# Kernel tuning notes

Hardware: AMD Instinct MI355X
Metric: run time of the kernel (lower is better)

Reference implementation:

```python
import jax, jax.numpy as jnp
from jax import lax

D_MODEL = 1024
BATCH = 2
SEQ = 8192
DEPTH = 1
DEC_BATCH = 32
DEC_SEQ = 1
PAST_LEN = 8192

HEAD_DIM = 64
HEADS_PER_GROUP = 8
WINDOWS = (128, 512, 2048)
DILATIONS = (1, 4, 16)
N_GROUPS = 3
GROUP_WIDTH = HEADS_PER_GROUP * HEAD_DIM
ATTN_WIDTH = N_GROUPS * GROUP_WIDTH
D_CONV = D_MODEL
CONV_WIDTH = 3
D_FF = 4 * D_MODEL
Q_BLOCK = 128
EPS = 1e-6
NEG = -1e30
IN_WIDTH = 3 * ATTN_WIDTH + 3 * D_CONV + 2 * D_MODEL
SPLIT_POINTS = (ATTN_WIDTH, 2 * ATTN_WIDTH, 3 * ATTN_WIDTH,
                3 * ATTN_WIDTH + D_CONV, 3 * ATTN_WIDTH + 2 * D_CONV,
                3 * ATTN_WIDTH + 3 * D_CONV, 3 * ATTN_WIDTH + 3 * D_CONV + D_MODEL)


def _rms_norm(x, g):
    xf = x.astype(jnp.float32)
    y = xf * lax.rsqrt(jnp.mean(xf * xf, axis=-1, keepdims=True) + EPS)
    return (y * g.astype(jnp.float32)).astype(x.dtype)


def _project(h, w_in):
    b, t, _ = h.shape
    p = jnp.einsum('btd,de->bte', h, w_in)
    q, k, v, c_b, c_c, c_h, g_a, g_c = jnp.split(p, SPLIT_POINTS, axis=-1)
    heads = (b, t, N_GROUPS, HEADS_PER_GROUP, HEAD_DIM)
    return q.reshape(heads), k.reshape(heads), v.reshape(heads), c_b, c_c * c_h, g_a, g_c


def _band_attention(q, k, v, band):
    n, mlen, h, d = q.shape
    nb = -(-mlen // Q_BLOCK)
    pad = nb * Q_BLOCK - mlen
    qb = jnp.pad(q, ((0, 0), (0, pad), (0, 0), (0, 0))).reshape(n, nb, Q_BLOCK, h, d)

    def key_blocks(t):
        tp = jnp.pad(t, ((0, 0), (Q_BLOCK, pad), (0, 0), (0, 0))).reshape(n, nb + 1, Q_BLOCK, h, d)
        return jnp.concatenate([tp[:, :-1], tp[:, 1:]], axis=2)

    kb, vb = key_blocks(k), key_blocks(v)
    s = jnp.einsum('nbqhd,nbkhd->nbhqk', qb, kb, preferred_element_type=jnp.float32) * (d ** -0.5)
    qi = jnp.arange(Q_BLOCK)[:, None]
    ki = jnp.arange(2 * Q_BLOCK)[None, :]
    rel = qi + Q_BLOCK - ki
    kpos = jnp.arange(nb)[:, None, None] * Q_BLOCK - Q_BLOCK + ki
    valid = (rel >= 0) & (rel <= band) & (kpos >= 0)
    s = jnp.where(valid[None, :, None], s, NEG)
    m = jnp.max(s, axis=-1)
    p = jnp.exp(s - m[..., None])
    den = jnp.sum(p, axis=-1)
    o = jnp.einsum('nbhqk,nbkhd->nbqhd', p, vb.astype(jnp.float32))
    o = o / jnp.swapaxes(den, -1, -2)[..., None]
    lse = jnp.swapaxes(m + jnp.log(den), -1, -2)
    o = o.reshape(n, nb * Q_BLOCK, h, d)[:, :mlen]
    lse = lse.reshape(n, nb * Q_BLOCK, h)[:, :mlen]
    return o, lse


def _dilated_prompt(q, k, v, dil, band):
    b, s, h, d = q.shape

    def split(t):
        return t.reshape(b, s // dil, dil, h, d).transpose(0, 2, 1, 3, 4).reshape(b * dil, s // dil, h, d)

    o, lse = _band_attention(split(q), split(k), split(v), band)
    o = o.reshape(b, dil, s // dil, h, d).transpose(0, 2, 1, 3, 4).reshape(b, s, h, d)
    lse = lse.reshape(b, dil, s // dil, h).transpose(0, 2, 1, 3).reshape(b, s, h)
    return o, lse


def _dilated_sample(q, kcat, vcat, n_past, dil, band):
    t = q.shape[1]
    idx = n_past + jnp.arange(t)[:, None] - dil * jnp.arange(band + 1)[None, :]
    valid = idx >= 0
    idx = jnp.maximum(idx, 0)
    kg = kcat[:, idx]
    vg = vcat[:, idx]
    s = jnp.einsum('bthd,btjhd->bthj', q, kg, preferred_element_type=jnp.float32) * (q.shape[-1] ** -0.5)
    s = jnp.where(valid[None, :, None, :], s, NEG)
    m = jnp.max(s, axis=-1)
    p = jnp.exp(s - m[..., None])
    den = jnp.sum(p, axis=-1)
    o = jnp.einsum('bthj,btjhd->bthd', p, vg.astype(jnp.float32)) / den[..., None]
    return o, m + jnp.log(den)


def _merge_groups(outs, lses):
    o = jnp.stack(outs, axis=0)
    alpha = jax.nn.softmax(jnp.stack(lses, axis=0), axis=0)
    a = jnp.sum(alpha[..., None] * o, axis=0)
    b, t = a.shape[:2]
    return a.reshape(b, t, GROUP_WIDTH)


def _causal_conv(u_ext, w):
    t = u_ext.shape[1] - (CONV_WIDTH - 1)
    y = w[0] * u_ext[:, 0:t]
    for j in range(1, CONV_WIDTH):
        y = y + w[j] * u_ext[:, j:j + t]
    return y


def _block_output(x, attn, conv_v, c_b, g_a, g_c, w_attn_o, w_conv_o, w_o,
                  w_ff1, w_ff2, g_mix_post, g_ffn_pre, g_ffn_post):
    a = attn.astype(x.dtype) @ w_attn_o
    c = (c_b * conv_v) @ w_conv_o
    mix = (jax.nn.sigmoid(g_a) * a + jax.nn.sigmoid(g_c) * c) @ w_o
    x = x + _rms_norm(mix, g_mix_post)
    h = _rms_norm(x, g_ffn_pre)
    f = jnp.square(jax.nn.relu(h @ w_ff1)) @ w_ff2
    return x + _rms_norm(f, g_ffn_post)


def setup_inputs(seed: int = 0) -> dict:
    key = jax.random.key(seed)
    ks = jax.random.split(key, 20)
    f32 = jnp.float32
    nrm = lambda k, shape, scale: jax.random.normal(k, shape, f32) * scale
    cache_shape = lambda w: (DEPTH, DEC_BATCH, min(w, PAST_LEN), 2, HEADS_PER_GROUP, HEAD_DIM)
    return {
        "x_prompt": nrm(ks[0], (BATCH, SEQ, D_MODEL), 1.0),
        "x_sample": nrm(ks[1], (DEC_BATCH, DEC_SEQ, D_MODEL), 1.0),
        "cache_kv_w128": nrm(ks[2], cache_shape(WINDOWS[0]), 1.0),
        "cache_kv_w512": nrm(ks[3], cache_shape(WINDOWS[1]), 1.0),
        "cache_kv_w2048": nrm(ks[4], cache_shape(WINDOWS[2]), 1.0),
        "state_conv": nrm(ks[5], (DEPTH, DEC_BATCH, CONV_WIDTH - 1, D_CONV), 1.0),
        "w_in": nrm(ks[6], (DEPTH, D_MODEL, IN_WIDTH), D_MODEL ** -0.5),
        "conv_w": nrm(ks[7], (DEPTH, CONV_WIDTH, D_CONV), CONV_WIDTH ** -0.5),
        "w_attn_o": nrm(ks[8], (DEPTH, GROUP_WIDTH, D_MODEL), GROUP_WIDTH ** -0.5),
        "w_conv_o": nrm(ks[9], (DEPTH, D_CONV, D_MODEL), D_CONV ** -0.5),
        "w_o": nrm(ks[10], (DEPTH, D_MODEL, D_MODEL), D_MODEL ** -0.5),
        "w_ff1": nrm(ks[11], (DEPTH, D_MODEL, D_FF), D_MODEL ** -0.5),
        "w_ff2": nrm(ks[12], (DEPTH, D_FF, D_MODEL), D_FF ** -0.5),
        "g_mix_pre": 1.0 + nrm(ks[13], (DEPTH, D_MODEL), 0.02),
        "g_mix_post": 1.0 + nrm(ks[14], (DEPTH, D_MODEL), 0.02),
        "g_ffn_pre": 1.0 + nrm(ks[15], (DEPTH, D_MODEL), 0.02),
        "g_ffn_post": 1.0 + nrm(ks[16], (DEPTH, D_MODEL), 0.02),
    }


def reference(x_prompt, x_sample, cache_kv_w128, cache_kv_w512, cache_kv_w2048, state_conv,
              w_in, conv_w, w_attn_o, w_conv_o, w_o, w_ff1, w_ff2,
              g_mix_pre, g_mix_post, g_ffn_pre, g_ffn_post):
    caches = (cache_kv_w128, cache_kv_w512, cache_kv_w2048)
    yp, ys = x_prompt, x_sample
    kv_p = [[] for _ in range(N_GROUPS)]
    kv_s = [[] for _ in range(N_GROUPS)]
    conv_p, conv_s = [], []
    for l in range(DEPTH):
        h = _rms_norm(yp, g_mix_pre[l])
        q, k, v, c_b, u, g_a, g_c = _project(h, w_in[l])
        outs, lses = [], []
        for g in range(N_GROUPS):
            o, lse = _dilated_prompt(q[:, :, g], k[:, :, g], v[:, :, g],
                                     DILATIONS[g], WINDOWS[g] // DILATIONS[g])
            outs.append(o)
            lses.append(lse)
            kv = jnp.stack([k[:, :, g], v[:, :, g]], axis=2)
            kv_p[g].append(kv[:, -min(WINDOWS[g], kv.shape[1]):])
        u_ext = jnp.pad(u, ((0, 0), (CONV_WIDTH - 1, 0), (0, 0)))
        conv_v = _causal_conv(u_ext, conv_w[l])
        conv_p.append(u_ext[:, -(CONV_WIDTH - 1):])
        yp = _block_output(yp, _merge_groups(outs, lses), conv_v, c_b, g_a, g_c,
                           w_attn_o[l], w_conv_o[l], w_o[l], w_ff1[l], w_ff2[l],
                           g_mix_post[l], g_ffn_pre[l], g_ffn_post[l])

        h = _rms_norm(ys, g_mix_pre[l])
        q, k, v, c_b, u, g_a, g_c = _project(h, w_in[l])
        outs, lses = [], []
        for g in range(N_GROUPS):
            buf = caches[g][l]
            n_past = buf.shape[1]
            cat = jnp.concatenate([buf, jnp.stack([k[:, :, g], v[:, :, g]], axis=2).astype(buf.dtype)], axis=1)
            o, lse = _dilated_sample(q[:, :, g], cat[:, :, 0], cat[:, :, 1], n_past,
                                     DILATIONS[g], WINDOWS[g] // DILATIONS[g])
            outs.append(o)
            lses.append(lse)
            kv_s[g].append(cat[:, -n_past:])
        u_ext = jnp.concatenate([state_conv[l].astype(u.dtype), u], axis=1)
        conv_v = _causal_conv(u_ext, conv_w[l])
        conv_s.append(u_ext[:, -(CONV_WIDTH - 1):])
        ys = _block_output(ys, _merge_groups(outs, lses), conv_v, c_b, g_a, g_c,
                           w_attn_o[l], w_conv_o[l], w_o[l], w_ff1[l], w_ff2[l],
                           g_mix_post[l], g_ffn_pre[l], g_ffn_post[l])

    kv_w128_prompt = jnp.stack(kv_p[0], axis=0)
    kv_w512_prompt = jnp.stack(kv_p[1], axis=0)
    kv_w2048_prompt = jnp.stack(kv_p[2], axis=0)
    conv_prompt = jnp.stack(conv_p, axis=0)
    kv_w128_sample = jnp.stack(kv_s[0], axis=0)
    kv_w512_sample = jnp.stack(kv_s[1], axis=0)
    kv_w2048_sample = jnp.stack(kv_s[2], axis=0)
    conv_sample = jnp.stack(conv_s, axis=0)
    return (yp, ys, kv_w128_prompt, kv_w512_prompt, kv_w2048_prompt, conv_prompt,
            kv_w128_sample, kv_w512_sample, kv_w2048_sample, conv_sample)
```

## Files before the change

kernel.hip:

```cpp
#include <hip/hip_runtime.h>
#include <hip/hip_cooperative_groups.h>
#include <cstdio>
#include <cstdint>
namespace cg = cooperative_groups;
namespace pg8 {
#define PG8_LAS __attribute__((address_space(3)))
typedef unsigned short bf16_t;
typedef short bf16x8 __attribute__((ext_vector_type(8)));
typedef float f32x4 __attribute__((ext_vector_type(4)));
typedef unsigned u32x4 __attribute__((ext_vector_type(4)));
constexpr int BM = 256, BK = 64, HALF = 128, HTB = HALF * BK * 2  , STAGE_BYTES = 8 * HTB, NXCD = 8, WGM = 8;

__host__ __device__ __forceinline__ int lds_byte(int r, int c) { const int st = (r >> 4) * 2 + (c >> 5), rr = r & 15, cc = c & 31, ob = rr * 64 + cc * 2; return st * 1024 + (ob ^ (((ob >> 9) & 1) << 5)); }
__host__ __device__ __forceinline__ void stage_rc(int b, int& R, int& C) { const int st = b / 1024, sb = b % 1024, swz = sb ^ (((sb >> 9) & 1) << 5); R = (st >> 1) * 16 + swz / 64; C = (st & 1) * 32 + (swz % 64) / 2; }
__host__ __device__ __forceinline__ int perm32(int rho) { const int n = rho >> 4, i = rho & 15; return 8 * (i >> 2) + 4 * n + (i & 3); }

struct Unit { int pm, pn; };
struct Gemm { const bf16_t* A; const bf16_t* Bt; int M, N, K; };

struct StaticOrder {
    int nM, nN, nwg, G, c;
    __host__ __device__ void init(int M, int N, int G_, int c_) { nM = M / BM; nN = N / BM; nwg = nM * nN; G = G_; c = c_; }
    __host__ __device__ bool next(int i, Unit& u) const {
        const long L = (long)i * G + c; if (L >= nwg) return false;
// ... 136 lines not shown
typedef short s16x4 __attribute__((ext_vector_type(4)));

constexpr int NP = 16384, NS = 32, MPAD = 16640, DM = 1024, INW = 9728, DFF = 4096, RQ = 16640, PCW = 5120;
constexpr float EPS = 1e-6f;
constexpr float C2 = 0.125f * 1.4426950408889634f;
constexpr int LDS_BYTES = 131072 + 256;
constexpr int NTHREADS = 512;

constexpr size_t O_YP = 0, O_YS = 16777216, O_KV128P = 16809984, O_KV512P = 17072128, O_KV2048P = 18120704, O_CONVP = 22315008,
                 O_KV128S = 22319104, O_KV512S = 26513408, O_KV2048S = 43290624, O_CONVS = 110399488;

constexpr size_t WS_WIN = 0;
constexpr size_t WS_WAO = WS_WIN + (size_t)INW * DM * 2;
constexpr size_t WS_WCO = WS_WAO + (size_t)DM * 512 * 2;
constexpr size_t WS_WO = WS_WCO + (size_t)DM * DM * 2;
constexpr size_t WS_WF1 = WS_WO + (size_t)DM * DM * 2;
constexpr size_t WS_WF2 = WS_WF1 + (size_t)DFF * DM * 2;
constexpr size_t WS_H = WS_WF2 + (size_t)DFF * DM * 2;
constexpr size_t QKV_SZ = (size_t)24 * RQ * 64 * 2;
constexpr size_t WS_Q = WS_H + (size_t)MPAD * DM * 2;
constexpr size_t WS_K = WS_Q + QKV_SZ, WS_V = WS_K + QKV_SZ;
constexpr size_t WS_HID = WS_Q;
constexpr size_t WS_PC = WS_V + QKV_SZ;
constexpr size_t WS_OG = WS_PC + (size_t)MPAD * PCW * 2;
constexpr size_t WS_LSE = WS_OG + (size_t)3 * NP * 512 * 2;
constexpr size_t WS_ATTN = WS_LSE + (size_t)3 * NP * 8 * 4;
constexpr size_t WS_CV = WS_ATTN + (size_t)MPAD * 512 * 2;
constexpr size_t WS_T = WS_CV + (size_t)MPAD * DM * 2;
constexpr size_t WS_MIXIN = WS_T + (size_t)MPAD * DM * 4;
constexpr size_t WS_MIX = WS_MIXIN + (size_t)MPAD * DM * 2;
constexpr size_t WS_H2 = WS_MIX + (size_t)MPAD * DM * 2;
constexpr size_t WS_F = WS_H2 + (size_t)MPAD * DM * 2;
constexpr size_t WS_SS = WS_F + (size_t)MPAD * DM * 2;
constexpr size_t WS_BAR = WS_SS + (size_t)2 * MPAD * 4;
constexpr size_t WS_SO = WS_BAR + 16384;
constexpr size_t WS_END = WS_SO + (size_t)(768 * 64 + 768) * 4;
static_assert((size_t)MPAD * DFF * 2 <= 3 * QKV_SZ, "hid overlay");

__device__ __forceinline__ unsigned pk_bf16(float lo, float hi) { return pg8::cvt_pk_bf16(lo, hi); }
__device__ __forceinline__ float bf_lo(unsigned w) { return __uint_as_float(w << 16); }
__device__ __forceinline__ float bf_hi(unsigned w) { return __uint_as_float(w & 0xffff0000u); }
__device__ __forceinline__ float bf2f(bf16_t v) { return __uint_as_float((unsigned)v << 16); }
__device__ __forceinline__ float sigm(float x) { return 1.f / (1.f + __expf(-x)); }
__device__ __forceinline__ void unpack8(const u32x4 w, float (&f)[8]) {
    f[0] = bf_lo(w.x); f[1] = bf_hi(w.x); f[2] = bf_lo(w.y); f[3] = bf_hi(w.y); f[4] = bf_lo(w.z); f[5] = bf_hi(w.z); f[6] = bf_lo(w.w); f[7] = bf_hi(w.w);
}
__device__ __forceinline__ u32x4 pack8(const float (&f)[8]) {
    u32x4 w; w.x = pk_bf16(f[0], f[1]); w.y = pk_bf16(f[2], f[3]); w.z = pk_bf16(f[4], f[5]); w.w = pk_bf16(f[6], f[7]); return w;
}
__device__ __forceinline__ float wave_sum(float v) {
#pragma unroll
    for (int o = 1; o < 64; o <<= 1) v += __shfl_xor(v, o);
    return v;
}
__device__ __forceinline__ float wave_max(float v) {
#pragma unroll
    for (int o = 1; o < 64; o <<= 1) v = fmaxf(v, __shfl_xor(v, o));
    return v;
}

struct EpiIn {
    static constexpr bool PERM = true, AFTER_DRAIN = false;
    bf16_t *Q, *PC;
    __device__ __forceinline__ void operator()(const f32x4 (&acc)[2][2][4][2], const pg8::Unit& u, int wr, int wc, int fr, int fq) const {
        const int colt = u.pn * 256, row0 = u.pm * 256 + wr * 64 + fr;
        if (colt < 4608) {
            const int which = colt / 1536, cin = colt - which * 1536;
            bf16_t* base = Q + (size_t)which * (QKV_SZ / 2);
            const int g = cin >> 9, sh = 2 * g;
#pragma unroll
            for (int ai = 0; ai < 2; ++ai)
#pragma unroll
                for (int m = 0; m < 4; ++m) {
                    const int row = row0 + ai * 128 + m * 16;
                    const int rowp = row < NP ? ((row & ~8191) | ((row & ((1 << sh) - 1)) << (13 - sh)) | ((row & 8191) >> sh)) : row;
#pragma unroll
                    for (int bj = 0; bj < 2; ++bj) {
                        const int cgc = cin + bj * 128 + wc * 32 + 8 * fq, h = (cgc >> 6) & 7, d = cgc & 63;
                        const f32x4 v0 = acc[ai][bj][m][0], v1 = acc[ai][bj][m][1];
                        u32x4 w; w.x = pk_bf16(v0[0], v0[1]); w.y = pk_bf16(v0[2], v0[3]); w.z = pk_bf16(v1[0], v1[1]); w.w = pk_bf16(v1[2], v1[3]);
                        *(u32x4*)(base + ((size_t)(g * 8 + h) * RQ + rowp) * 64 + d) = w;
                    }
                }
        } else {
            const int c0 = colt - 4608 + wc * 32 + 8 * fq;
#pragma unroll
            for (int ai = 0; ai < 2; ++ai)
#pragma unroll
                for (int m = 0; m < 4; ++m) {
                    bf16_t* rowp = PC + (size_t)(row0 + ai * 128 + m * 16) * PCW + c0;
#pragma unroll
                    for (int bj = 0; bj < 2; ++bj) {
                        const f32x4 v0 = acc[ai][bj][m][0], v1 = acc[ai][bj][m][1];
                        u32x4 w; w.x = pk_bf16(v0[0], v0[1]); w.y = pk_bf16(v0[2], v0[3]); w.z = pk_bf16(v1[0], v1[1]); w.w = pk_bf16(v1[2], v1[3]);
                        *(u32x4*)(rowp + bj * 128) = w;
                    }
                }
        }
    }
};

struct EpiGateA {
    static constexpr bool PERM = true, AFTER_DRAIN = false;
    const bf16_t* PC; bf16_t* T;
    __device__ __forceinline__ void operator()(const f32x4 (&acc)[2][2][4][2], const pg8::Unit& u, int wr, int wc, int fr, int fq) const {
        const int row0 = u.pm * 256 + wr * 64 + fr, col0 = u.pn * 256 + wc * 32 + 8 * fq;
#pragma unroll
        for (int ai = 0; ai < 2; ++ai)
#pragma unroll
            for (int m = 0; m < 4; ++m) {
                const int row = row0 + ai * 128 + m * 16;
#pragma unroll
                for (int bj = 0; bj < 2; ++bj) {
                    const int col = col0 + bj * 128;
                    float gt[8]; unpack8(*(const u32x4*)(PC + (size_t)row * PCW + 3072 + col), gt);
                    const f32x4 v0 = acc[ai][bj][m][0], v1 = acc[ai][bj][m][1];
                    float o[8];
#pragma unroll
                    for (int j = 0; j < 4; ++j) { o[j] = sigm(gt[j]) * v0[j]; o[4 + j] = sigm(gt[4 + j]) * v1[j]; }
                    *(u32x4*)(T + (size_t)row * DM + col) = pack8(o);
                }
            }
    }
};

struct EpiGateC {
    static constexpr bool PERM = true, AFTER_DRAIN = false;
    const bf16_t* PC; const bf16_t* T; bf16_t* O;
    __device__ __forceinline__ void operator()(const f32x4 (&acc)[2][2][4][2], const pg8::Unit& u, int wr, int wc, int fr, int fq) const {
        const int row0 = u.pm * 256 + wr * 64 + fr, col0 = u.pn * 256 + wc * 32 + 8 * fq;
#pragma unroll
        for (int ai = 0; ai < 2; ++ai)
#pragma unroll
            for (int m = 0; m < 4; ++m) {
                const int row = row0 + ai * 128 + m * 16;
#pragma unroll
                for (int bj = 0; bj < 2; ++bj) {
                    const int col = col0 + bj * 128;
                    float gt[8]; unpack8(*(const u32x4*)(PC + (size_t)row * PCW + 4096 + col), gt);
                    float tt[8]; unpack8(*(const u32x4*)(T + (size_t)row * DM + col), tt);
                    const f32x4 v0 = acc[ai][bj][m][0], v1 = acc[ai][bj][m][1];
                    float o[8];
#pragma unroll
                    for (int j = 0; j < 4; ++j) { o[j] = tt[j] + sigm(gt[j]) * v0[j]; o[4 + j] = tt[4 + j] + sigm(gt[4 + j]) * v1[j]; }
                    *(u32x4*)(O + (size_t)row * DM + col) = pack8(o);
                }
            }
    }
};

struct EpiSS {
    static constexpr bool PERM = true, AFTER_DRAIN = false;
    bf16_t* O; float* ss;
    __device__ __forceinline__ void operator()(const f32x4 (&acc)[2][2][4][2], const pg8::Unit& u, int wr, int wc, int fr, int fq) const {
        const int row0 = u.pm * 256 + wr * 64 + fr, col0 = u.pn * 256 + wc * 32 + 8 * fq;
#pragma unroll
        for (int ai = 0; ai < 2; ++ai)
#pragma unroll
            for (int m = 0; m < 4; ++m) {
                const int row = row0 + ai * 128 + m * 16;
                float s = 0.f;
#pragma unroll
                for (int bj = 0; bj < 2; ++bj) {
                    const f32x4 v0 = acc[ai][bj][m][0], v1 = acc[ai][bj][m][1];
                    u32x4 w; w.x = pk_bf16(v0[0], v0[1]); w.y = pk_bf16(v0[2], v0[3]); w.z = pk_bf16(v1[0], v1[1]); w.w = pk_bf16(v1[2], v1[3]);
                    *(u32x4*)(O + (size_t)row * DM + col0 + bj * 128) = w;
#pragma unroll
                    for (int j = 0; j < 4; ++j) s += v0[j] * v0[j] + v1[j] * v1[j];
                }
                s += __shfl_xor(s, 16); s += __shfl_xor(s, 32);
                if (fq == 0) atomicAdd(ss + row, s);
            }
    }
};

struct EpiRelu2 {
    static constexpr bool PERM = true, AFTER_DRAIN = false;
    bf16_t* O;
    __device__ __forceinline__ void operator()(const f32x4 (&acc)[2][2][4][2], const pg8::Unit& u, int wr, int wc, int fr, int fq) const {
        const int row0 = u.pm * 256 + wr * 64 + fr, col0 = u.pn * 256 + wc * 32 + 8 * fq;
#pragma unroll
        for (int ai = 0; ai < 2; ++ai)
#pragma unroll
            for (int m = 0; m < 4; ++m) {
                bf16_t* rowp = O + (size_t)(row0 + ai * 128 + m * 16) * DFF + col0;
#pragma unroll
                for (int bj = 0; bj < 2; ++bj) {
                    f32x4 v0 = acc[ai][bj][m][0], v1 = acc[ai][bj][m][1];
#pragma unroll
                    for (int j = 0; j < 4; ++j) { const float a = fmaxf(v0[j], 0.f), b = fmaxf(v1[j], 0.f); v0[j] = a * a; v1[j] = b * b; }
                    u32x4 w; w.x = pk_bf16(v0[0], v0[1]); w.y = pk_bf16(v0[2], v0[3]); w.z = pk_bf16(v1[0], v1[1]); w.w = pk_bf16(v1[2], v1[3]);
                    *(u32x4*)(rowp + bj * 128) = w;
                }
            }
    }
};

__device__ __forceinline__ void transpose_item(const float* W, int K, int N, bf16_t* WT, LAS float* scr, int item, int lane) {
    const int nblk = N >> 5, kb = item / nblk, nb = item - kb * nblk, k0 = 64 * kb, n0 = 32 * nb;
#pragma unroll 8
    for (int i = 0; i < 32; ++i) { const int kk = 2 * i + (lane >> 5); scr[kk * 33 + (lane & 31)] = W[(size_t)(k0 + kk) * N + n0 + (lane & 31)]; }
    asm volatile("s_waitcnt lgkmcnt(0)" ::: "memory");
    const int c = lane & 7;
#pragma unroll
    for (int j = 0; j < 4; ++j) {
        const int n = (lane >> 3) + 8 * j; const LAS float* s = scr + (8 * c) * 33 + n;
        u32x4 o; o.x = pk_bf16(s[0 * 33], s[1 * 33]); o.y = pk_bf16(s[2 * 33], s[3 * 33]); o.z = pk_bf16(s[4 * 33], s[5 * 33]); o.w = pk_bf16(s[6 * 33], s[7 * 33]);
        *(u32x4*)(WT + (size_t)(n0 + n) * K + k0 + 8 * c) = o;
    }
    asm volatile("s_waitcnt lgkmcnt(0)" ::: "memory");
}

__device__ __forceinline__ void rms_row_bf16(const float* xrow, const float* g, bf16_t* orow, int lane) {
    const f32x4* xr = (const f32x4*)xrow + lane; f32x4 v[4]; float s = 0.f;
#pragma unroll
    for (int j = 0; j < 4; ++j) { v[j] = xr[64 * j]; s += (v[j].x * v[j].x + v[j].y * v[j].y) + (v[j].z * v[j].z + v[j].w * v[j].w); }
    const float rs = rsqrtf(wave_sum(s) * (1.f / DM) + EPS);
#pragma unroll
    for (int j = 0; j < 4; ++j) {
        const f32x4 gg = ((const f32x4*)g)[lane + 64 * j];
        u32x2 o; o.x = pk_bf16(v[j].x * rs * gg.x, v[j].y * rs * gg.y); o.y = pk_bf16(v[j].z * rs * gg.z, v[j].w * rs * gg.w);
        ((u32x2*)orow)[lane + 64 * j] = o;
    }
}

__device__ __forceinline__ void shift_copy(const float* src, float* dst, int L, size_t gtid, size_t gthreads) {
    const size_t per_b = (size_t)L * 256, total = 32 * per_b, valid = (size_t)(L - 1) * 256;
    const f32x4* s4 = (const f32x4*)src; f32x4* d4 = (f32x4*)dst;
#pragma unroll 4
    for (size_t i = gtid; i < total; i += gthreads) {
        const size_t rem = i & (per_b - 1);
        if (rem < valid) { const f32x4 v = __builtin_nontemporal_load(s4 + i + 256); __builtin_nontemporal_store(v, d4 + i); }
    }
}

__device__ __forceinline__ s16x4 vtr(const LAS unsigned char* p) {
    typedef short v4i16_t __attribute__((ext_vector_type(4)));
    return __builtin_bit_cast(s16x4, __builtin_amdgcn_ds_read_tr16_b64_v4i16((LAS v4i16_t*)p));
}
__device__ __forceinline__ int crow(int r, int hi) { return (r & 3) + 8 * (r >> 2) + 4 * hi; }

__device__ __forceinline__ void attn_prompt_task(int task, const bf16_t* Qb, const bf16_t* Kb, const bf16_t* Vb, bf16_t* OG, float* LSE, LAS unsigned char* wl, int lane) {
    const int gh = task >> 9, blk = task & 511, g = gh >> 3, h = gh & 7, sh = 2 * g;
    const int R0 = blk << 5, b = R0 >> 13, off = R0 & 8191, lrb = 13 - sh;
    const int c = off >> lrb, m0 = off & ((1 << lrb) - 1);
    const int qi = lane & 31, hi = lane >> 5;
    const size_t hb = (size_t)gh * RQ;
    bf16x8 qf[4];
    { const bf16_t* qp = Qb + (hb + R0 + qi) * 64 + hi * 8;
#pragma unroll
      for (int ks = 0; ks < 4; ++ks) qf[ks] = *(const bf16x8*)(qp + ks * 16); }
    const int jfirst = m0 >= 128 ? 0 : ((128 - m0) >> 5);
    f32x16 O0, O1;
#pragma unroll
    for (int i = 0; i < 16; ++i) { O0[i] = 0.f; O1[i] = 0.f; }
    float m_run = -1e30f, l_run = 0.f;
    const int kwo = (lane >> 3) * 144 + (lane & 7) * 16;
    const int vwo = 4608 + ((lane & 7) >> 2) * 2048 + (lane >> 3) * 64 + (lane & 3) * 16;
    const int kro = qi * 144 + hi * 16;
    const int vro = 4608 + (4 * hi + ((lane & 15) >> 2)) * 64 + ((lane >> 4) & 1) * 32 + (lane & 3) * 8;
    u32x4 krA[4], vrA[4], krB[4], vrB[4];
    const size_t eb = (hb + (size_t)(R0 - 128)) * 64 + lane * 8;
    {
#pragma unroll
        for (int it = 0; it < 4; ++it) { krA[it] = *(const u32x4*)(Kb + eb + (size_t)jfirst * 2048 + it * 512); vrA[it] = *(const u32x4*)(Vb + eb + (size_t)jfirst * 2048 + it * 512); }
        if (jfirst < 4) {
#pragma unroll
            for (int it = 0; it < 4; ++it) { krB[it] = *(const u32x4*)(Kb + eb + (size_t)(jfirst + 1) * 2048 + it * 512); vrB[it] = *(const u32x4*)(Vb + eb + (size_t)(jfirst + 1) * 2048 + it * 512); }
        }
    }
#define ATT_BLOCK(J, KR, VR) do { const int j = (J); \
        asm volatile("" ::: "memory"); \
        _Pragma("unroll") for (int it = 0; it < 4; ++it) { *(LAS u32x4*)(wl + kwo + it * 8 * 144) = KR[it]; *(LAS u32x4*)(wl + vwo + it * 8 * 64) = VR[it]; } \
        asm volatile("" ::: "memory"); \
        if (j + 2 < 5) { _Pragma("unroll") for (int it = 0; it < 4; ++it) { KR[it] = *(const u32x4*)(Kb + eb + (size_t)(j + 2) * 2048 + it * 512); VR[it] = *(const u32x4*)(Vb + eb + (size_t)(j + 2) * 2048 + it * 512); } } \
        f32x16 S; \
        _Pragma("unroll") for (int i = 0; i < 16; ++i) S[i] = 0.f; \
        _Pragma("unroll") for (int ks = 0; ks < 4; ++ks) { const bf16x8 kf = *(const LAS bf16x8*)(wl + kro + ks * 32); S = __builtin_amdgcn_mfma_f32_32x32x16_bf16(kf, qf[ks], S, 0, 0, 0); } \
        float mx = -1e30f; \
        _Pragma("unroll") for (int i = 0; i < 16; ++i) { const int kk = crow(i, hi); float sv = S[i] * C2; if (j == 0 && kk < qi) sv = -1e30f; if (j == 4 && kk > qi) sv = -1e30f; S[i] = sv; mx = fmaxf(mx, sv); } \
        mx = fmaxf(mx, __shfl_xor(mx, 32)); \
        const float m_new = fmaxf(m_run, mx), corr = __builtin_amdgcn_exp2f(m_run - m_new); \
        float ps = 0.f; \
        _Pragma("unroll") for (int i = 0; i < 16; ++i) { const float p = __builtin_amdgcn_exp2f(S[i] - m_new); S[i] = p; ps += p; } \
        l_run = l_run * corr + ps; m_run = m_new; \
        _Pragma("unroll") for (int i = 0; i < 16; ++i) { O0[i] *= corr; O1[i] *= corr; } \
        bf16x8 pb[2]; \
        _Pragma("unroll") for (int s2 = 0; s2 < 2; ++s2) { u32x4 w; w.x = pk_bf16(S[8 * s2 + 0], S[8 * s2 + 1]); w.y = pk_bf16(S[8 * s2 + 2], S[8 * s2 + 3]); w.z = pk_bf16(S[8 * s2 + 4], S[8 * s2 + 5]); w.w = pk_bf16(S[8 * s2 + 6], S[8 * s2 + 7]); pb[s2] = __builtin_bit_cast(bf16x8, w); } \
        _Pragma("unroll") for (int s2 = 0; s2 < 2; ++s2) { _Pragma("unroll") for (int db = 0; db < 2; ++db) { \
                const s16x4 av = vtr(wl + vro + db * 2048 + s2 * 1024), bq = vtr(wl + vro + db * 2048 + s2 * 1024 + 512); \
                bf16x8 vf; vf[0] = av[0]; vf[1] = av[1]; vf[2] = av[2]; vf[3] = av[3]; vf[4] = bq[0]; vf[5] = bq[1]; vf[6] = bq[2]; vf[7] = bq[3]; \
// ... 27 lines not shown
    const f32x4* k0p = (const f32x4*)(cache + ((size_t)(b * L + (lane << sh)) * 2) * 512 + h * 64);
    const f32x4* k1p = (const f32x4*)(cache + ((size_t)(b * L + ((lane + 64) << sh)) * 2) * 512 + h * 64);
    f32x4 ka[16], kb[16];
#pragma unroll
    for (int d4 = 0; d4 < 16; ++d4) { ka[d4] = k0p[d4]; kb[d4] = k1p[d4]; }
    float s0 = 0.f, s1 = 0.f;
#pragma unroll
    for (int d4 = 0; d4 < 16; ++d4) {
        const float q0 = __int_as_float(__builtin_amdgcn_readlane(__float_as_int(qv), 4 * d4 + 0)), q1 = __int_as_float(__builtin_amdgcn_readlane(__float_as_int(qv), 4 * d4 + 1));
        const float q2 = __int_as_float(__builtin_amdgcn_readlane(__float_as_int(qv), 4 * d4 + 2)), q3 = __int_as_float(__builtin_amdgcn_readlane(__float_as_int(qv), 4 * d4 + 3));
        s0 += ka[d4].x * q0 + ka[d4].y * q1 + ka[d4].z * q2 + ka[d4].w * q3;
        s1 += kb[d4].x * q0 + kb[d4].y * q1 + kb[d4].z * q2 + kb[d4].w * q3;
    }
    const float kn = bf2f(Kb[rowq + lane]);
    float sn = wave_sum(kn * qv);
    s0 *= C2; s1 *= C2; sn *= C2;
    const float mx = fmaxf(wave_max(fmaxf(s0, s1)), sn);
    const float p0 = exp2f(s0 - mx), p1 = exp2f(s1 - mx), pn = exp2f(sn - mx);
    const float l = wave_sum(p0 + p1) + pn;
    asm volatile("" ::: "memory");
    pl[lane] = p0; pl[64 + lane] = p1;
    asm volatile("s_waitcnt lgkmcnt(0)" ::: "memory");
    const int kq = lane >> 4, d4l = lane & 15;
    const f32x4* vp4 = (const f32x4*)(cache + ((size_t)(b * L) * 2 + 1) * 512 + h * 64) + d4l;
    f32x4 vv[32];
#pragma unroll
    for (int i = 0; i < 32; ++i) vv[i] = vp4[(size_t)((4 * i + kq) << sh) * 256];
    f32x4 oa = {0.f, 0.f, 0.f, 0.f};
#pragma unroll
    for (int i = 0; i < 32; ++i) oa += vv[i] * pl[4 * i + kq];
    asm volatile("s_waitcnt lgkmcnt(0)" ::: "memory");
#pragma unroll
    for (int e = 0; e < 4; ++e) { oa[e] += __shfl_xor(oa[e], 16); oa[e] += __shfl_xor(oa[e], 32); }
    if (lane < 16) {
        const u32x2 vn = *(const u32x2*)(Vb + rowq + 4 * lane);
        const float il = 1.f / l;
        f32x4 o; o.x = (oa.x + pn * bf_lo(vn.x)) * il; o.y = (oa.y + pn * bf_hi(vn.x)) * il; o.z = (oa.z + pn * bf_lo(vn.y)) * il; o.w = (oa.w + pn * bf_hi(vn.y)) * il;
        ((f32x4*)(SO + (size_t)task * 64))[lane] = o;
        if (lane == 0) SL[task] = mx + log2f(l);
    }
}

template <int K>
__device__ __forceinline__ void skinny_tile(const bf16_t* A, int lda, const bf16_t* Bt, int n0, LAS float* red, int wave, int lane, float& r0, float& r1) {
    constexpr int KW = K / 8, NS16 = KW / 16;
    const bf16_t* ap = A + (size_t)(lane & 31) * lda + wave * KW + (lane >> 5) * 8;
    const bf16_t* bp = Bt + (size_t)(n0 + (lane & 31)) * K + wave * KW + (lane >> 5) * 8;
    f32x16 acc;
#pragma unroll
    for (int i = 0; i < 16; ++i) acc[i] = 0.f;
    constexpr int UN = NS16 < 8 ? NS16 : 8;
    for (int s0 = 0; s0 < NS16; s0 += UN) {
        bf16x8 av[UN], bv[UN];
#pragma unroll
        for (int u = 0; u < UN; ++u) { av[u] = *(const bf16x8*)(ap + (s0 + u) * 16); bv[u] = *(const bf16x8*)(bp + (s0 + u) * 16); }
#pragma unroll
        for (int u = 0; u < UN; ++u) acc = __builtin_amdgcn_mfma_f32_32x32x16_bf16(av[u], bv[u], acc, 0, 0, 0);
    }
    const int hi = lane >> 5;
#pragma unroll
    for (int i = 0; i < 16; ++i) red[wave * 1024 + crow(i, hi) * 32 + (lane & 31)] = acc[i];
    __syncthreads();
    const int t = threadIdx.x;
    float a0 = 0.f, a1 = 0.f;
#pragma unroll
    for (int w = 0; w < 8; ++w) { a0 += red[w * 1024 + 2 * t]; a1 += red[w * 1024 + 2 * t + 1]; }
    r0 = a0; r1 = a1;
    __syncthreads();
}

__device__ __forceinline__ void conv_prompt_task(int task, const bf16_t* PC, const float* cw, bf16_t* CV, float* out, int lane) {
    const int strip = task >> 1, col = (task & 1) * 512 + lane * 8;
    const int row_base = strip * 16, t0 = row_base & 8191, b = row_base >> 13;
    float w0[8], w1[8], w2[8], u1[8], u2[8];
    { const f32x4 a = *(const f32x4*)(cw + col), bq = *(const f32x4*)(cw + col + 4);
      const f32x4 c = *(const f32x4*)(cw + 1024 + col), d = *(const f32x4*)(cw + 1024 + col + 4);
      const f32x4 e = *(const f32x4*)(cw + 2048 + col), f = *(const f32x4*)(cw + 2048 + col + 4);
#pragma unroll
      for (int j = 0; j < 4; ++j) { w0[j] = a[j]; w0[4 + j] = bq[j]; w1[j] = c[j]; w1[4 + j] = d[j]; w2[j] = e[j]; w2[4 + j] = f[j]; } }
    if (t0 == 0) {
#pragma unroll
        for (int j = 0; j < 8; ++j) { u1[j] = 0.f; u2[j] = 0.f; }
    } else {
        float a[8], bq[8];
        unpack8(*(const u32x4*)(PC + (size_t)(row_base - 2) * PCW + 1024 + col), a); unpack8(*(const u32x4*)(PC + (size_t)(row_base - 2) * PCW + 2048 + col), bq);
#pragma unroll
        for (int j = 0; j < 8; ++j) u2[j] = a[j] * bq[j];
        unpack8(*(const u32x4*)(PC + (size_t)(row_base - 1) * PCW + 1024 + col), a); unpack8(*(const u32x4*)(PC + (size_t)(row_base - 1) * PCW + 2048 + col), bq);
#pragma unroll
        for (int j = 0; j < 8; ++j) u1[j] = a[j] * bq[j];
    }
#pragma unroll 4
    for (int r = 0; r < 16; ++r) {
        const size_t row = (size_t)(row_base + r);
        float cc[8], ch[8], cb[8], o[8];
        unpack8(*(const u32x4*)(PC + row * PCW + 1024 + col), cc); unpack8(*(const u32x4*)(PC + row * PCW + 2048 + col), ch); unpack8(*(const u32x4*)(PC + row * PCW + col), cb);
#pragma unroll
        for (int j = 0; j < 8; ++j) { const float u = cc[j] * ch[j]; o[j] = cb[j] * (w0[j] * u2[j] + w1[j] * u1[j] + w2[j] * u); u2[j] = u1[j]; u1[j] = u; }
        *(u32x4*)(CV + row * DM + col) = pack8(o);
        if (t0 + r >= 8190) {
            float* op = out + O_CONVP + (size_t)(b * 2 + (t0 + r - 8190)) * 1024 + col;
            f32x4 x0, x1;
#pragma unroll
            for (int j = 0; j < 4; ++j) { x0[j] = u1[j]; x1[j] = u1[4 + j]; }
            *(f32x4*)op = x0; *(f32x4*)(op + 4) = x1;
        }
    }
}

__device__ __forceinline__ void norm1_row(const float* xrow, const bf16_t* mrow, float ss, const float* gpost, const float* gpre, bf16_t* x1row, bf16_t* h2row, int lane) {
    const float rs1 = rsqrtf(ss * (1.f / DM) + EPS);
    f32x4 v[4]; float s = 0.f;
#pragma unroll
    for (int j = 0; j < 4; ++j) {
        const f32x4 xv = ((const f32x4*)xrow)[lane + 64 * j], gp = ((const f32x4*)gpost)[lane + 64 * j];
        const u32x2 mw = ((const u32x2*)mrow)[lane + 64 * j];
        v[j].x = xv.x + bf_lo(mw.x) * rs1 * gp.x; v[j].y = xv.y + bf_hi(mw.x) * rs1 * gp.y; v[j].z = xv.z + bf_lo(mw.y) * rs1 * gp.z; v[j].w = xv.w + bf_hi(mw.y) * rs1 * gp.w;
        s += (v[j].x * v[j].x + v[j].y * v[j].y) + (v[j].z * v[j].z + v[j].w * v[j].w);
    }
    const float rs2 = rsqrtf(wave_sum(s) * (1.f / DM) + EPS);
#pragma unroll
    for (int j = 0; j < 4; ++j) {
        const f32x4 gg = ((const f32x4*)gpre)[lane + 64 * j];
        { u32x2 xo; xo.x = pk_bf16(v[j].x, v[j].y); xo.y = pk_bf16(v[j].z, v[j].w); ((u32x2*)x1row)[lane + 64 * j] = xo; }
        u32x2 o; o.x = pk_bf16(v[j].x * rs2 * gg.x, v[j].y * rs2 * gg.y); o.y = pk_bf16(v[j].z * rs2 * gg.z, v[j].w * rs2 * gg.w);
        ((u32x2*)h2row)[lane + 64 * j] = o;
    }
}
__device__ __forceinline__ void norm2_row(float* yrow, const bf16_t* x1row, const bf16_t* frow, float ss, const float* gpost, int lane) {
    const float rs = rsqrtf(ss * (1.f / DM) + EPS);
#pragma unroll
    for (int j = 0; j < 4; ++j) {
        const u32x2 xw = ((const u32x2*)x1row)[lane + 64 * j]; const f32x4 gp = ((const f32x4*)gpost)[lane + 64 * j];
        const u32x2 mw = ((const u32x2*)frow)[lane + 64 * j];
        f32x4 xv;
        xv.x = bf_lo(xw.x) + bf_lo(mw.x) * rs * gp.x; xv.y = bf_hi(xw.x) + bf_hi(mw.x) * rs * gp.y; xv.z = bf_lo(xw.y) + bf_lo(mw.y) * rs * gp.z; xv.w = bf_hi(xw.y) + bf_hi(mw.y) * rs * gp.w;
        ((f32x4*)yrow)[lane + 64 * j] = xv;
    }
}

#define WIN ((bf16_t*)(ws + WS_WIN))
#define WAO ((bf16_t*)(ws + WS_WAO))
#define WCO ((bf16_t*)(ws + WS_WCO))
#define WO ((bf16_t*)(ws + WS_WO))
#define WF1 ((bf16_t*)(ws + WS_WF1))
#define WF2 ((bf16_t*)(ws + WS_WF2))
#define H ((bf16_t*)(ws + WS_H))
#define Qb ((bf16_t*)(ws + WS_Q))
#define Kb ((bf16_t*)(ws + WS_K))
#define Vb ((bf16_t*)(ws + WS_V))
#define HID ((bf16_t*)(ws + WS_HID))
#define PC ((bf16_t*)(ws + WS_PC))
#define OG ((bf16_t*)(ws + WS_OG))
#define LSE ((float*)(ws + WS_LSE))
#define ATTN ((bf16_t*)(ws + WS_ATTN))
#define CV ((bf16_t*)(ws + WS_CV))
#define T ((bf16_t*)(ws + WS_T))
#define X1 ((bf16_t*)(ws + WS_T))
#define MIXIN ((bf16_t*)(ws + WS_MIXIN))
#define MIX ((bf16_t*)(ws + WS_MIX))
#define H2 ((bf16_t*)(ws + WS_H2))
#define Fb ((bf16_t*)(ws + WS_F))
#define SS ((float*)(ws + WS_SS))
#ifndef REP_P1
#define REP_P1 1
#endif
#ifndef REP_SYNC
#define REP_SYNC 1
#endif
#ifndef REP_P0
#define REP_P0 1
#endif
#ifndef REP_P2
#define REP_P2 1
#endif
constexpr int CPY_N = 16;
constexpr size_t CPY_T0 = (size_t)32 * 128 * 256, CPY_T1 = CPY_T0 + (size_t)32 * 512 * 256, CPY_TOT = CPY_T1 + (size_t)32 * 2048 * 256;
struct CopyOrder : pg8::StaticOrder {
    const f32x4 *s0, *s1, *s2; f32x4 *d0, *d1, *d2;
    mutable int ui;
    __device__ __forceinline__ bool next(int i, pg8::Unit& u) const {
// ... 30 lines not shown
#define XB_XGEN(j)  (2304 + 64 * (j))
#define XB_TOP      3328
#define XB_TOPGEN   3392
#define XCD_BAR_WORDS 3456
#define XB_SPIN_CAP (1u << 18)

__device__ __forceinline__ unsigned xb_ld(unsigned* p)              { return __hip_atomic_load(p, __ATOMIC_RELAXED, __HIP_MEMORY_SCOPE_AGENT); }
__device__ __forceinline__ unsigned xb_add(unsigned* p, unsigned v) { return __hip_atomic_fetch_add(p, v, __ATOMIC_RELAXED, __HIP_MEMORY_SCOPE_AGENT); }
__device__ __forceinline__ unsigned xb_xcc_id() { return (unsigned)__builtin_amdgcn_s_getreg((3 << 11) | 20) & 0xFu; }
#define XB_SPIN(cond, bar) do { unsigned _sp = 0; while (cond) { __builtin_amdgcn_s_sleep(1); \
    if ((++_sp & 255u) == 0u) { if (xb_ld(&(bar)[XB_TMO])) break; if (_sp > XB_SPIN_CAP) { atomicAdd(&(bar)[XB_TMO], 1u); break; } } } } while (0)

struct XcdBarrier {
    unsigned* bar; unsigned x;
    volatile LAS unsigned* st;
};

__device__ __forceinline__ XcdBarrier xcd_barrier_post(unsigned* bar, volatile LAS unsigned* st) {
    XcdBarrier b; b.bar = bar; b.x = xb_xcc_id(); b.st = st;
    if (threadIdx.x == 0) (void)xb_add(&bar[XB_XCNT(b.x)], 1u);
    return b;
}
__device__ __forceinline__ void xcd_barrier_complete(unsigned* bar, unsigned x, unsigned& nloc, unsigned& nx) {
    const unsigned G = gridDim.x * gridDim.y * gridDim.z;
    unsigned sum, cnt, mine, sp = 0u;
    for (;;) {
        sum = 0u; cnt = 0u; mine = 0u;
#pragma unroll
        for (unsigned j = 0; j < 16; ++j) { const unsigned c = xb_ld(&bar[XB_XCNT(j)]); sum += c; cnt += (c > 0u) ? 1u : 0u; mine = (j == x) ? c : mine; }
        if (sum == G) break;
        __builtin_amdgcn_s_sleep(1);
        if ((++sp & 255u) == 0u) { if (xb_ld(&bar[XB_TMO])) break; if (sp > XB_SPIN_CAP) { atomicAdd(&bar[XB_TMO], 1u); break; } }
    }
    nloc = mine > 0u ? mine : 1u; nx = cnt > 0u ? cnt : 1u;
}

__device__ __forceinline__ void xcd_barrier(const XcdBarrier& b) {
    asm volatile("s_waitcnt vmcnt(0)" ::: "memory");
    __syncthreads();
    if (threadIdx.x == 0) {
        unsigned* bar = b.bar;
        __builtin_amdgcn_s_waitcnt(0);
        unsigned nloc = b.st[0], nx = b.st[1];
        if (nloc == 0u) { xcd_barrier_complete(bar, b.x, nloc, nx); b.st[0] = nloc; b.st[1] = nx; }
        const unsigned old = xb_add(&bar[XB_XSUB(b.x)], 1u);
        const unsigned gen = old / nloc;
        if (old + 1u == (gen + 1u) * nloc) {
            __builtin_amdgcn_fence(__ATOMIC_RELEASE, "agent");
            asm volatile("s_waitcnt vmcnt(0)" ::: "memory");
            const unsigned og = xb_add(&bar[XB_TOP], 1u);
            const unsigned tg = og / nx;
            if (og + 1u == (tg + 1u) * nx) xb_add(&bar[XB_TOPGEN], 1u);
            else XB_SPIN(xb_ld(&bar[XB_TOPGEN]) == tg, bar);
            __builtin_amdgcn_fence(__ATOMIC_ACQUIRE, "agent");
            xb_add(&bar[XB_XGEN(b.x)], 1u);
            asm volatile("s_waitcnt vmcnt(0)" ::: "memory");
        } else {
            XB_SPIN(xb_ld(&bar[XB_XGEN(b.x)]) == gen, bar);
            __builtin_amdgcn_fence(__ATOMIC_ACQUIRE, "agent");
            asm volatile("s_waitcnt vmcnt(0)" ::: "memory");
        }
    }
    __syncthreads();
}

struct Args { const float* in[17]; float* out; unsigned char* ws; };

__global__ void __launch_bounds__(NTHREADS, 2) fwd_kernel(Args a) {
    extern __shared__ __attribute__((aligned(16))) unsigned char lds_raw[];
    cg::grid_group grid = cg::this_grid();
    LAS unsigned char* lds = (LAS unsigned char*)lds_raw;
    const int tid = threadIdx.x, lane = tid & 63, wave = __builtin_amdgcn_readfirstlane(tid >> 6);
    const int G = gridDim.x, gw = blockIdx.x * 8 + wave, NGW = G * 8;
    const size_t gtid = (size_t)blockIdx.x * NTHREADS + tid, gthreads = (size_t)G * NTHREADS;
    unsigned char* ws = a.ws; float* out = a.out;
    volatile LAS unsigned* bst = (volatile LAS unsigned*)(lds + 131072);
    if (tid == 0) { bst[0] = 0u; bst[1] = 0u; }
    __syncthreads();
    XcdBarrier xbar = xcd_barrier_post((unsigned*)(ws + WS_BAR), bst);
    if (a.ws == nullptr) grid.sync();
    {
        LAS float* scr = (LAS float*)(lds + wave * 8448);
        constexpr int I_IN = (DM / 64) * (INW / 32);
        for (int it = gw; it < I_IN; it += NGW) transpose_item(a.in[6], DM, INW, WIN, scr, it, lane);
        for (int m = gw; m < NP + NS; m += NGW) {
            const float* xr = m < NP ? a.in[0] + (size_t)m * DM : a.in[1] + (size_t)(m - NP) * DM;
            rms_row_bf16(xr, a.in[13], H + (size_t)m * DM, lane);
        }
        for (size_t i = gtid; i < (size_t)2 * MPAD; i += gthreads) SS[i] = 0.f;
    }
    xcd_barrier(xbar);

    {
        const int sb = ((int)blockIdx.x + G - (G >> 1)) % G;
        for (int tile = sb; tile < INW / 32; tile += (G >> 1)) {
            if (sb >= (G >> 1)) break;
            float r0, r1; skinny_tile<DM>(H + (size_t)NP * DM, DM, WIN, tile * 32, (LAS float*)lds, wave, lane, r0, r1);
            const int b = tid >> 4, col = tile * 32 + 2 * (tid & 15);
            if (col < 4608) {
                const int which = col / 1536, cin = col - which * 1536, g = cin >> 9, h = (cin >> 6) & 7, d = cin & 63;
                *(unsigned*)(Qb + (size_t)which * (QKV_SZ / 2) + ((size_t)(g * 8 + h) * RQ + NP + b) * 64 + d) = pk_bf16(r0, r1);
                if (which) {
                    const int L = 128 << (2 * g); const size_t ob = g == 0 ? O_KV128S : (g == 1 ? O_KV512S : O_KV2048S);
                    float* o = out + ob + (((size_t)b * L + (L - 1)) * 2 + (which - 1)) * 512 + h * 64 + d;
                    o[0] = r0; o[1] = r1;
                }
            } else {
                *(unsigned*)(PC + (size_t)(NP + b) * PCW + (col - 4608)) = pk_bf16(r0, r1);
            }
        }
        pg8::Gemm g{H, WIN, NP, INW, DM}; CopyOrder S; S.init(NP, INW, G, (int)blockIdx.x);
        S.s0 = (const f32x4*)a.in[2]; S.s1 = (const f32x4*)a.in[3]; S.s2 = (const f32x4*)a.in[4];
        S.d0 = (f32x4*)(out + O_KV128S); S.d1 = (f32x4*)(out + O_KV512S); S.d2 = (f32x4*)(out + O_KV2048S); S.ui = 0;
        EpiIn E{Qb, PC};
        pg8::gemm_phase<EpiIn, CopyOrder, true, true>(lds, g, S, E);
        if ((int)blockIdx.x >= (G >> 1)) {
            const int tid = threadIdx.x, lane = tid & 63, wave = __builtin_amdgcn_readfirstlane(tid >> 6);
            LAS float* scr = (LAS float*)(lds + wave * 8448);
            constexpr int I_AO = (512 / 64) * (DM / 32), I_CO = (DM / 64) * (DM / 32), I_O = I_CO, I_F1 = (DM / 64) * (DFF / 32), I_F2 = (DFF / 64) * (DM / 32);
            constexpr int NIT = I_AO + I_CO + I_O + I_F1 + I_F2;
            const int hw = ((int)blockIdx.x - (G >> 1)) * 8 + wave, HW = (G - (G >> 1)) * 8;
            for (int it = hw; it < NIT; it += HW) {
                int r = it;
                if (r < I_AO) { transpose_item(a.in[8], 512, DM, WAO, scr, r, lane); continue; } r -= I_AO;
                if (r < I_CO) { transpose_item(a.in[9], DM, DM, WCO, scr, r, lane); continue; } r -= I_CO;
                if (r < I_O) { transpose_item(a.in[10], DM, DM, WO, scr, r, lane); continue; } r -= I_O;
                if (r < I_F1) { transpose_item(a.in[11], DM, DFF, WF1, scr, r, lane); continue; } r -= I_F1;
                transpose_item(a.in[12], DFF, DM, WF2, scr, r, lane);
            }
            const size_t ht = (size_t)((int)blockIdx.x - (G >> 1)) * NTHREADS + tid, HT = (size_t)(G - (G >> 1)) * NTHREADS;
            const f32x4* s2 = (const f32x4*)a.in[4]; f32x4* d2 = (f32x4*)(out + O_KV2048S);
#pragma unroll 4
            for (size_t f = CPY_HOOK + ht; f < CPY_TOT; f += HT) {
                const size_t r = f - CPY_T1;
                if ((r & (2048 * 256 - 1)) < 2047 * 256) { const f32x4 v = __builtin_nontemporal_load(s2 + r + 256); __builtin_nontemporal_store(v, d2 + r); }
            }
        }
    }
    xcd_barrier(xbar);

    {
        LAS unsigned char* wl = lds + wave * 8704;
        for (int t = gw; t < 3 * 8 * 512; t += NGW) attn_prompt_task(t, Qb, Kb, Vb, OG, LSE, wl, lane);
#if REP_P2 == 2
        for (int t = gw; t < 3 * 8 * 512; t += NGW) attn_prompt_task(t, Qb, Kb, Vb, OG, LSE, wl, lane);
#endif
        for (int t = NGW - 1 - gw; t < 768; t += NGW) attn_sample_task(t, Qb, Kb, Vb, a.in[2], a.in[3], a.in[4], (float*)(ws + WS_SO), (float*)(ws + WS_SO) + 768 * 64, (LAS float*)wl, lane);
        for (int t = gw; t < 2048; t += NGW) conv_prompt_task(t, PC, a.in[7], CV, out, lane);
        for (size_t i = gtid; i < 32 * 128; i += gthreads) {
            const int b = (int)(i >> 7), col = (int)(i & 127) * 8; const size_t row = (size_t)(NP + b);
            float cc[8], ch[8], cb[8], o[8];
            unpack8(*(const u32x4*)(PC + row * PCW + 1024 + col), cc); unpack8(*(const u32x4*)(PC + row * PCW + 2048 + col), ch); unpack8(*(const u32x4*)(PC + row * PCW + col), cb);
            const float* st = a.in[5] + (size_t)b * 2048 + col; const float* cw = a.in[7] + col;
            float* oc = out + O_CONVS + (size_t)b * 2048 + col;
#pragma unroll
            for (int j = 0; j < 8; ++j) {
                const float u = cc[j] * ch[j], s0 = st[j], s1 = st[1024 + j];
                o[j] = cb[j] * (cw[j] * s0 + cw[1024 + j] * s1 + cw[2048 + j] * u);
                oc[j] = s1; oc[1024 + j] = u;
            }
            *(u32x4*)(CV + row * DM + col) = pack8(o);
        }
#pragma unroll
        for (int g = 0; g < 3; ++g) {
            const int sh = 2 * g, W = 128 << sh; float* dst = out + (g == 0 ? O_KV128P : (g == 1 ? O_KV512P : O_KV2048P));
            for (size_t i = gtid; i < (size_t)256 * W; i += gthreads) {
                const int d8 = (int)(i & 7), h = (int)(i >> 3) & 7, kv = (int)(i >> 6) & 1; const int br = (int)(i >> 7), r = br & (W - 1), b = br >> (7 + sh);
                const int t = 8192 - W + r, rowp = (b << 13) | ((t & ((1 << sh) - 1)) << (13 - sh)) | (t >> sh);
                float f[8]; unpack8(*(const u32x4*)((kv ? Vb : Kb) + ((size_t)(g * 8 + h) * RQ + rowp) * 64 + d8 * 8), f);
                float* o = dst + i * 8;
                *(f32x4*)o = (f32x4){f[0], f[1], f[2], f[3]}; *(f32x4*)(o + 4) = (f32x4){f[4], f[5], f[6], f[7]};
            }
        }
    }
    xcd_barrier(xbar);

    for (size_t i = gtid; i < (size_t)NP * 64; i += gthreads) {
        const size_t row = i >> 6; const int hd = (int)(i & 63), h = hd >> 3;
        const float L0 = LSE[row * 8 + h], L1 = LSE[((size_t)NP + row) * 8 + h], L2 = LSE[((size_t)2 * NP + row) * 8 + h];
        const float M = fmaxf(fmaxf(L0, L1), L2);
        float w0 = exp2f(L0 - M), w1 = exp2f(L1 - M), w2 = exp2f(L2 - M); const float inv = 1.f / (w0 + w1 + w2); w0 *= inv; w1 *= inv; w2 *= inv;
        float x0[8], x1[8], x2[8], o[8];
        unpack8(*(const u32x4*)(OG + row * 512 + hd * 8), x0); unpack8(*(const u32x4*)(OG + ((size_t)NP + row) * 512 + hd * 8), x1); unpack8(*(const u32x4*)(OG + ((size_t)2 * NP + row) * 512 + hd * 8), x2);
#pragma unroll
        for (int j = 0; j < 8; ++j) o[j] = w0 * x0[j] + w1 * x1[j] + w2 * x2[j];
        *(u32x4*)(ATTN + row * 512 + hd * 8) = pack8(o);
    }
    {
        const float* SO = (const float*)(ws + WS_SO); const float* SL = SO + 768 * 64;
        for (size_t i = gtid; i < (size_t)NS * 8 * 64; i += gthreads) {
            const int bh = (int)(i >> 6), d = (int)(i & 63);
            const float L0 = SL[bh], L1 = SL[256 + bh], L2 = SL[512 + bh];
            const float M = fmaxf(fmaxf(L0, L1), L2);
            const float w0 = exp2f(L0 - M), w1 = exp2f(L1 - M), w2 = exp2f(L2 - M);
            const float o = (w0 * SO[(size_t)bh * 64 + d] + w1 * SO[(size_t)(256 + bh) * 64 + d] + w2 * SO[(size_t)(512 + bh) * 64 + d]) / (w0 + w1 + w2);
            ATTN[(size_t)(NP + (bh >> 3)) * 512 + (bh & 7) * 64 + d] = (bf16_t)(pk_bf16(o, 0.f) & 0xffffu);
        }
    }
    xcd_barrier(xbar);

    {
        if ((int)blockIdx.x < DM / 32) {
            const int n0 = (int)blockIdx.x * 32; float a0, a1, c0, c1;
            skinny_tile<512>(ATTN + (size_t)NP * 512, 512, WAO, n0, (LAS float*)lds, wave, lane, a0, a1);
            skinny_tile<DM>(CV + (size_t)NP * DM, DM, WCO, n0, (LAS float*)lds, wave, lane, c0, c1);
            const int b = tid >> 4, col = n0 + 2 * (tid & 15);
            const unsigned ga = *(const unsigned*)(PC + (size_t)(NP + b) * PCW + 3072 + col), gc = *(const unsigned*)(PC + (size_t)(NP + b) * PCW + 4096 + col);
            *(unsigned*)(MIXIN + (size_t)(NP + b) * DM + col) = pk_bf16(sigm(bf_lo(ga)) * a0 + sigm(bf_lo(gc)) * c0, sigm(bf_hi(ga)) * a1 + sigm(bf_hi(gc)) * c1);
        }
        pg8::StaticOrder S; S.init(NP, DM, G, (int)blockIdx.x);
        { pg8::Gemm g{ATTN, WAO, NP, DM, 512}; EpiGateA E{PC, T}; pg8::gemm_phase<EpiGateA, pg8::StaticOrder, true, true>(lds, g, S, E); }
        { pg8::Gemm g{CV, WCO, NP, DM, DM}; EpiGateC E{PC, T, MIXIN}; pg8::gemm_phase<EpiGateC, pg8::StaticOrder, true, true>(lds, g, S, E); }
    }
    xcd_barrier(xbar);

    {
        if ((int)blockIdx.x < DM / 32) {
            const int n0 = (int)blockIdx.x * 32; float r0, r1;
            skinny_tile<DM>(MIXIN + (size_t)NP * DM, DM, WO, n0, (LAS float*)lds, wave, lane, r0, r1);
            const int b = tid >> 4, col = n0 + 2 * (tid & 15);
            *(unsigned*)(MIX + (size_t)(NP + b) * DM + col) = pk_bf16(r0, r1);
            float sq = r0 * r0 + r1 * r1; sq += __shfl_xor(sq, 1); sq += __shfl_xor(sq, 2); sq += __shfl_xor(sq, 4); sq += __shfl_xor(sq, 8);
            if ((tid & 15) == 0) atomicAdd(SS + NP + b, sq);
        }
        pg8::Gemm g{MIXIN, WO, NP, DM, DM}; pg8::StaticOrder S; S.init(NP, DM, G, (int)blockIdx.x);
        EpiSS E{MIX, SS};
        pg8::gemm_phase<EpiSS, pg8::StaticOrder, true, true>(lds, g, S, E);
    }
    xcd_barrier(xbar);

    for (int m = gw; m < NP + NS; m += NGW) {
        const float* xr = m < NP ? a.in[0] + (size_t)m * DM : a.in[1] + (size_t)(m - NP) * DM;
        norm1_row(xr, MIX + (size_t)m * DM, SS[m], a.in[14], a.in[15], X1 + (size_t)m * DM, H2 + (size_t)m * DM, lane);
    }
    xcd_barrier(xbar);
// ... 58 lines not shown
```

Baseline: 1.001 ms.

## Fuse conv C*h product into input-projection GEMM epilogue via permuted weight columns

The transposed input-projection weights are permuted so that each 256-wide output tile holds matching 128-column slices of conv_C and conv_h. The GEMM epilogue then multiplies them and stores only the product C*h into the PC buffer. The prompt conv task now reads one precomputed stream instead of two and skips the multiply, which cuts global reads in the conv stage. The sample path still multiplies separately, so it reads the permuted C and h columns; the sample skinny GEMM writes raw columns into PC, and that layout must stay consistent with the epilogue's interleaved layout.

```diff
diff --git a/kernel.hip b/kernel.hip
--- a/kernel.hip
+++ b/kernel.hip
@@ -242,6 +242,16 @@
                         *(u32x4*)(base + ((size_t)(g * 8 + h) * RQ + rowp) * 64 + d) = w;
                     }
                 }
+        } else if (colt >= 5632 && colt < 7680) {
+            const int c0 = 1024 + ((colt - 5632) >> 8) * 128 + wc * 32 + 8 * fq;
+#pragma unroll
+            for (int ai = 0; ai < 2; ++ai)
+#pragma unroll
+                for (int m = 0; m < 4; ++m) {
+                    const f32x4 v0 = acc[ai][0][m][0] * acc[ai][1][m][0], v1 = acc[ai][0][m][1] * acc[ai][1][m][1];
+                    u32x4 w; w.x = pk_bf16(v0[0], v0[1]); w.y = pk_bf16(v0[2], v0[3]); w.z = pk_bf16(v1[0], v1[1]); w.w = pk_bf16(v1[2], v1[3]);
+                    *(u32x4*)(PC + (size_t)(row0 + ai * 128 + m * 16) * PCW + c0) = w;
+                }
         } else {
             const int c0 = colt - 4608 + wc * 32 + 8 * fq;
 #pragma unroll
@@ -356,8 +366,15 @@
     }
 };
 
+__device__ __forceinline__ int win_phys(int n) {
+    if (n < 5632 || n >= 7680) return n;
+    const int j = n - 5632;
+    return j < 1024 ? 5632 + (j >> 7) * 256 + (j & 127) : 5632 + ((j - 1024) >> 7) * 256 + 128 + (j & 127);
+}
+template <bool PERMUTE_WIN = false>
 __device__ __forceinline__ void transpose_item(const float* W, int K, int N, bf16_t* WT, LAS float* scr, int item, int lane) {
     const int nblk = N >> 5, kb = item / nblk, nb = item - kb * nblk, k0 = 64 * kb, n0 = 32 * nb;
+    const int n0p = PERMUTE_WIN ? win_phys(n0) : n0;
 #pragma unroll 8
     for (int i = 0; i < 32; ++i) { const int kk = 2 * i + (lane >> 5); scr[kk * 33 + (lane & 31)] = W[(size_t)(k0 + kk) * N + n0 + (lane & 31)]; }
     asm volatile("s_waitcnt lgkmcnt(0)" ::: "memory");
@@ -366,7 +383,7 @@
     for (int j = 0; j < 4; ++j) {
         const int n = (lane >> 3) + 8 * j; const LAS float* s = scr + (8 * c) * 33 + n;
         u32x4 o; o.x = pk_bf16(s[0 * 33], s[1 * 33]); o.y = pk_bf16(s[2 * 33], s[3 * 33]); o.z = pk_bf16(s[4 * 33], s[5 * 33]); o.w = pk_bf16(s[6 * 33], s[7 * 33]);
-        *(u32x4*)(WT + (size_t)(n0 + n) * K + k0 + 8 * c) = o;
+        *(u32x4*)(WT + (size_t)(n0p + n) * K + k0 + 8 * c) = o;
     }
     asm volatile("s_waitcnt lgkmcnt(0)" ::: "memory");
 }
@@ -560,21 +577,16 @@
 #pragma unroll
         for (int j = 0; j < 8; ++j) { u1[j] = 0.f; u2[j] = 0.f; }
     } else {
-        float a[8], bq[8];
-        unpack8(*(const u32x4*)(PC + (size_t)(row_base - 2) * PCW + 1024 + col), a); unpack8(*(const u32x4*)(PC + (size_t)(row_base - 2) * PCW + 2048 + col), bq);
-#pragma unroll
-        for (int j = 0; j < 8; ++j) u2[j] = a[j] * bq[j];
-        unpack8(*(const u32x4*)(PC + (size_t)(row_base - 1) * PCW + 1024 + col), a); unpack8(*(const u32x4*)(PC + (size_t)(row_base - 1) * PCW + 2048 + col), bq);
-#pragma unroll
-        for (int j = 0; j < 8; ++j) u1[j] = a[j] * bq[j];
+        unpack8(*(const u32x4*)(PC + (size_t)(row_base - 2) * PCW + 1024 + col), u2);
+        unpack8(*(const u32x4*)(PC + (size_t)(row_base - 1) * PCW + 1024 + col), u1);
     }
 #pragma unroll 4
     for (int r = 0; r < 16; ++r) {
         const size_t row = (size_t)(row_base + r);
-        float cc[8], ch[8], cb[8], o[8];
-        unpack8(*(const u32x4*)(PC + row * PCW + 1024 + col), cc); unpack8(*(const u32x4*)(PC + row * PCW + 2048 + col), ch); unpack8(*(const u32x4*)(PC + row * PCW + col), cb);
-#pragma unroll
-        for (int j = 0; j < 8; ++j) { const float u = cc[j] * ch[j]; o[j] = cb[j] * (w0[j] * u2[j] + w1[j] * u1[j] + w2[j] * u); u2[j] = u1[j]; u1[j] = u; }
+        float uu[8], cb[8], o[8];
+        unpack8(*(const u32x4*)(PC + row * PCW + 1024 + col), uu); unpack8(*(const u32x4*)(PC + row * PCW + col), cb);
+#pragma unroll
+        for (int j = 0; j < 8; ++j) { const float u = uu[j]; o[j] = cb[j] * (w0[j] * u2[j] + w1[j] * u1[j] + w2[j] * u); u2[j] = u1[j]; u1[j] = u; }
         *(u32x4*)(CV + row * DM + col) = pack8(o);
         if (t0 + r >= 8190) {
             float* op = out + O_CONVP + (size_t)(b * 2 + (t0 + r - 8190)) * 1024 + col;
@@ -771,7 +783,7 @@
     {
         LAS float* scr = (LAS float*)(lds + wave * 8448);
         constexpr int I_IN = (DM / 64) * (INW / 32);
-        for (int it = gw; it < I_IN; it += NGW) transpose_item(a.in[6], DM, INW, WIN, scr, it, lane);
+        for (int it = gw; it < I_IN; it += NGW) transpose_item<true>(a.in[6], DM, INW, WIN, scr, it, lane);
         for (int m = gw; m < NP + NS; m += NGW) {
             const float* xr = m < NP ? a.in[0] + (size_t)m * DM : a.in[1] + (size_t)(m - NP) * DM;
             rms_row_bf16(xr, a.in[13], H + (size_t)m * DM, lane);
@@ -839,7 +851,8 @@
         for (size_t i = gtid; i < 32 * 128; i += gthreads) {
             const int b = (int)(i >> 7), col = (int)(i & 127) * 8; const size_t row = (size_t)(NP + b);
             float cc[8], ch[8], cb[8], o[8];
-            unpack8(*(const u32x4*)(PC + row * PCW + 1024 + col), cc); unpack8(*(const u32x4*)(PC + row * PCW + 2048 + col), ch); unpack8(*(const u32x4*)(PC + row * PCW + col), cb);
+            const int pcol = 1024 + (col >> 7) * 256 + (col & 127);
+            unpack8(*(const u32x4*)(PC + row * PCW + pcol), cc); unpack8(*(const u32x4*)(PC + row * PCW + pcol + 128), ch); unpack8(*(const u32x4*)(PC + row * PCW + col), cb);
             const float* st = a.in[5] + (size_t)b * 2048 + col; const float* cw = a.in[7] + col;
             float* oc = out + O_CONVS + (size_t)b * 2048 + col;
 #pragma unroll
```

Result: no change. 987.1 us (-1.4%).
